# Performance work log

Hardware: AMD Instinct MI355X
Metric: run time of the kernel (lower is better)

Reference implementation:

```python
"""Two layers of a hybrid autoregressive decoder trunk with sandwich RMSNorm.

Layer 0 (even): one combined input projection feeds two parallel head groups:
  A = sliding-window GQA (window 128, banded blocks) with ALiBi and per-head sinks,
  B = causal multi-scale pooling mixer (trailing windows 2/4/8/16, cumsum form).
  Each branch is gated by SiLU of its own gate columns; the gated outputs are
  concatenated into one output projection.
Layer 1 (odd): Conformer convolution module (GLU -> causal depthwise conv k=31 ->
  channel LayerNorm -> swish), gated by a SiLU path, then output projection.
Each layer: x <- x + RMSNorm_post(mixer(RMSNorm_pre(x))).

Inputs: x (BATCH, SEQ, D_MODEL) float32 plus parameters. Output: (BATCH, SEQ, D_MODEL).
"""
import jax, jax.numpy as jnp
from jax import lax
import numpy as np

D_MODEL = 1024
BATCH = 4
SEQ = 8192
DEPTH = 2

HEAD_DIM = 64
Q_HEADS = 8
KV_HEADS = 2
GROUP = Q_HEADS // KV_HEADS
ATTN_WIDTH = Q_HEADS * HEAD_DIM
KV_WIDTH = KV_HEADS * HEAD_DIM
WINDOW = 128
BLOCK = 128
POOL_WIDTH = D_MODEL - ATTN_WIDTH
POOL_WINDOWS = (2, 4, 8, 16)
POOL_GROUPS = len(POOL_WINDOWS)
POOL_GC = POOL_WIDTH // POOL_GROUPS
EVEN_IN = ATTN_WIDTH + 2 * KV_WIDTH + ATTN_WIDTH + POOL_WIDTH + POOL_WIDTH
EVEN_MIX = ATTN_WIDTH + POOL_WIDTH
CONV_WIDTH = D_MODEL
CONV_K = 31
ODD_IN = 3 * CONV_WIDTH
EPS = 1e-6
NEG = -1e30
N_EVEN = (DEPTH + 1) // 2
N_ODD = DEPTH // 2


def rms_norm(x, g):
    xf = x.astype(jnp.float32)
    y = xf * lax.rsqrt(jnp.mean(xf * xf, axis=-1, keepdims=True) + EPS)
    return (y * g.astype(jnp.float32)).astype(x.dtype)


def alibi_slopes(n):
    return jnp.exp2(-8.0 * jnp.arange(1, n + 1, dtype=jnp.float32) / n)


def sliding_window_attention(q, k, v, sinks):
    B, S, _ = q.shape
    nb = S // BLOCK
    q = q.reshape(B, nb, BLOCK, KV_HEADS, GROUP, HEAD_DIM)
    k = k.reshape(B, nb, BLOCK, KV_HEADS, HEAD_DIM)
    v = v.reshape(B, nb, BLOCK, KV_HEADS, HEAD_DIM)
    kpad = jnp.zeros_like(k[:, :1])
    vpad = jnp.zeros_like(v[:, :1])
    kk = jnp.concatenate([jnp.concatenate([kpad, k[:, :-1]], axis=1), k], axis=2)
    vv = jnp.concatenate([jnp.concatenate([vpad, v[:, :-1]], axis=1), v], axis=2)
    scores = jnp.einsum('bnqkgd,bnskd->bnkgqs', q, kk).astype(jnp.float32) * (HEAD_DIM ** -0.5)
    qi = jnp.arange(BLOCK)[:, None] + BLOCK
    sj = jnp.arange(2 * BLOCK)[None, :]
    dist = qi - sj
    key_pos = jnp.arange(nb)[:, None, None] * BLOCK + sj[None] - BLOCK
    valid = (dist >= 0)[None] & (dist < WINDOW)[None] & (key_pos >= 0)
    slopes = alibi_slopes(Q_HEADS).reshape(KV_HEADS, GROUP)
    bias = -slopes[:, :, None, None] * dist.astype(jnp.float32)
    scores = jnp.where(valid[None, :, None, None], scores + bias, NEG)
    sink = sinks.astype(jnp.float32).reshape(KV_HEADS, GROUP)[None, None, :, :, None, None]
    mx = jnp.maximum(jnp.max(scores, axis=-1, keepdims=True), sink)
    p = jnp.exp(scores - mx)
    p = p / (jnp.sum(p, axis=-1, keepdims=True) + jnp.exp(sink - mx))
    out = jnp.einsum('bnkgqs,bnskd->bnqkgd', p.astype(vv.dtype), vv)
    return out.reshape(B, S, ATTN_WIDTH)


def multiscale_pool(u, pool_w, pool_scale):
    B, S, _ = u.shape
    uf = u.astype(jnp.float32).reshape(B, S, POOL_GROUPS, POOL_GC)
    cs = jnp.concatenate([jnp.zeros_like(uf[:, :1]), jnp.cumsum(uf, axis=1)], axis=1)
    t = jnp.arange(S)[:, None]
    win = jnp.array(POOL_WINDOWS, dtype=jnp.int32)[None, :]
    lo = jnp.maximum(t + 1 - win, 0)
    cnt = (t + 1 - lo).astype(jnp.float32)
    lower = cs[:, lo, jnp.arange(POOL_GROUPS)[None, :]]
    pooled = (cs[:, 1:] - lower) / cnt[None, :, :, None] - uf
    y = jnp.einsum('bsgc,gcd->bsgd', pooled, pool_w.astype(jnp.float32))
    y = y * pool_scale.astype(jnp.float32).reshape(POOL_GROUPS, POOL_GC)
    return y.reshape(B, S, POOL_WIDTH).astype(u.dtype)


def even_mixer(h, w_in, sinks, pool_w, pool_scale, w_out):
    proj = h @ w_in
    splits = np.cumsum([ATTN_WIDTH, KV_WIDTH, KV_WIDTH, ATTN_WIDTH, POOL_WIDTH]).tolist()
    q, k, v, ga, u, gb = jnp.split(proj, splits, axis=-1)
    ya = sliding_window_attention(q, k, v, sinks).astype(h.dtype) * jax.nn.silu(ga)
    yb = multiscale_pool(u, pool_w, pool_scale) * jax.nn.silu(gb)
    return jnp.concatenate([ya, yb], axis=-1) @ w_out


def odd_mixer(h, w_in, dw_w, dw_b, ln_g, ln_b, w_out):
    proj = h @ w_in
    a, b, gate = jnp.split(proj, [CONV_WIDTH, 2 * CONV_WIDTH], axis=-1)
    glu = a * jax.nn.sigmoid(b)
    conv = lax.conv_general_dilated(
        glu, dw_w.astype(glu.dtype), window_strides=(1,), padding=[(CONV_K - 1, 0)],
        dimension_numbers=('NWC', 'WIO', 'NWC'), feature_group_count=CONV_WIDTH)
    cf = conv.astype(jnp.float32) + dw_b.astype(jnp.float32)
    mu = jnp.mean(cf, axis=-1, keepdims=True)
    var = jnp.mean(jnp.square(cf - mu), axis=-1, keepdims=True)
    cn = (cf - mu) * lax.rsqrt(var + EPS) * ln_g.astype(jnp.float32) + ln_b.astype(jnp.float32)
    y = jax.nn.silu(cn).astype(h.dtype) * jax.nn.silu(gate)
    return y @ w_out


def setup_inputs(seed: int = 0) -> dict:
    key = jax.random.key(seed)
    ks = jax.random.split(key, 16)
    f32 = jnp.float32
    nrm = lambda k, shape, s: jax.random.normal(k, shape, f32) * s
    return {
        'x': nrm(ks[0], (BATCH, SEQ, D_MODEL), 1.0),
        'pre_norm': 1.0 + nrm(ks[1], (DEPTH, D_MODEL), 0.05),
        'post_norm': 1.0 + nrm(ks[2], (DEPTH, D_MODEL), 0.05),
        'a_w_in': nrm(ks[3], (N_EVEN, D_MODEL, EVEN_IN), D_MODEL ** -0.5),
        'a_sinks': nrm(ks[4], (N_EVEN, Q_HEADS), 0.5),
        'b_pool_w': nrm(ks[5], (N_EVEN, POOL_GROUPS, POOL_GC, POOL_GC), POOL_GC ** -0.5),
        'b_pool_scale': 1.0 + nrm(ks[6], (N_EVEN, POOL_WIDTH), 0.1),
        'ab_w_out': nrm(ks[7], (N_EVEN, EVEN_MIX, D_MODEL), EVEN_MIX ** -0.5),
        'c_w_in': nrm(ks[8], (N_ODD, D_MODEL, ODD_IN), D_MODEL ** -0.5),
        'c_dw_w': nrm(ks[9], (N_ODD, CONV_K, 1, CONV_WIDTH), CONV_K ** -0.5),
        'c_dw_b': nrm(ks[10], (N_ODD, CONV_WIDTH), 0.02),
        'c_ln_g': 1.0 + nrm(ks[11], (N_ODD, CONV_WIDTH), 0.05),
        'c_ln_b': nrm(ks[12], (N_ODD, CONV_WIDTH), 0.02),
        'c_w_out': nrm(ks[13], (N_ODD, CONV_WIDTH, D_MODEL), CONV_WIDTH ** -0.5),
    }


def reference(x, pre_norm, post_norm, a_w_in, a_sinks, b_pool_w, b_pool_scale, ab_w_out,
              c_w_in, c_dw_w, c_dw_b, c_ln_g, c_ln_b, c_w_out):
    for layer in range(DEPTH):
        h = rms_norm(x, pre_norm[layer])
        if layer % 2 == 0:
            i = layer // 2
            y = even_mixer(h, a_w_in[i], a_sinks[i], b_pool_w[i], b_pool_scale[i], ab_w_out[i])
        else:
            i = layer // 2
            y = odd_mixer(h, c_w_in[i], c_dw_w[i], c_dw_b[i], c_ln_g[i], c_ln_b[i], c_w_out[i])
        x = x + rms_norm(y, post_norm[layer])
    return x
```

## Files before the change

### kernel.hip

```cpp
#include <hip/hip_runtime.h>
#include <hip/hip_cooperative_groups.h>
#include <cstdio>
#include <cstdint>
namespace cg = cooperative_groups;
#define N_LAUNCH_MODE 1
namespace pg8 {
#define PG8_LAS __attribute__((address_space(3)))
typedef unsigned short bf16_t;
typedef short bf16x8 __attribute__((ext_vector_type(8)));
typedef float f32x4 __attribute__((ext_vector_type(4)));
typedef unsigned u32x4 __attribute__((ext_vector_type(4)));
constexpr int BM = 256, BK = 64, HALF = 128, HTB = HALF * BK * 2  , STAGE_BYTES = 8 * HTB, NXCD = 8, WGM = 8;

__host__ __device__ __forceinline__ int lds_byte(int r, int c) { const int st = (r >> 4) * 2 + (c >> 5), rr = r & 15, cc = c & 31, ob = rr * 64 + cc * 2; return st * 1024 + (ob ^ (((ob >> 9) & 1) << 5)); }
__host__ __device__ __forceinline__ void stage_rc(int b, int& R, int& C) { const int st = b / 1024, sb = b % 1024, swz = sb ^ (((sb >> 9) & 1) << 5); R = (st >> 1) * 16 + swz / 64; C = (st & 1) * 32 + (swz % 64) / 2; }
__host__ __device__ __forceinline__ int perm32(int rho) { const int n = rho >> 4, i = rho & 15; return 8 * (i >> 2) + 4 * n + (i & 3); }

struct Unit { int pm, pn; };
struct Gemm { const bf16_t* A; const bf16_t* Bt; int M, N, K; };

struct StaticOrder {
    int nM, nN, nwg, G, c;
    __host__ __device__ void init(int M, int N, int G_, int c_) { nM = M / BM; nN = N / BM; nwg = nM * nN; G = G_; c = c_; }
    __host__ __device__ bool next(int i, Unit& u) const {
// ... 163 lines not shown
}

constexpr int BATCH = 4, SEQ = 8192, DM = 1024, TOK = BATCH * SEQ;
constexpr int P0W = 2304, P1W = 3072;
constexpr float EPS = 1e-6f, LOG2E = 1.4426950408889634f;
constexpr size_t MiB = 1u << 20;
constexpr size_t WS_WIN0 = 0, WS_WOUT0 = 5 * MiB, WS_WIN1 = 7 * MiB, WS_WOUT1 = 13 * MiB, WS_POOL = 15 * MiB;
constexpr size_t WS_H = 16 * MiB;
constexpr size_t WS_Y = 80 * MiB;
constexpr size_t WS_PROJ = 144 * MiB;
constexpr size_t WS_END = 336 * MiB;
constexpr int LDS_BYTES = 147456;
#ifndef N_LAUNCH_MODE
#define N_LAUNCH_MODE 1
#endif
constexpr int NPHASE = 9;

typedef unsigned short bf16;
typedef short bf16x8 __attribute__((ext_vector_type(8)));
typedef short s16x4 __attribute__((ext_vector_type(4)));
typedef float f32x16 __attribute__((ext_vector_type(16)));
typedef float f32x4 __attribute__((ext_vector_type(4)));
typedef float f32x2 __attribute__((ext_vector_type(2)));
typedef unsigned u32x4 __attribute__((ext_vector_type(4)));
typedef unsigned u32x2 __attribute__((ext_vector_type(2)));
typedef __bf16 bf16x2_t __attribute__((ext_vector_type(2)));

__device__ __forceinline__ float bflo(unsigned u) { return __uint_as_float(u << 16); }
__device__ __forceinline__ float bfhi(unsigned u) { return __uint_as_float(u & 0xffff0000u); }
__device__ __forceinline__ unsigned pk2(float lo, float hi) { f32x2 v = {lo, hi}; bf16x2_t b = __builtin_convertvector(v, bf16x2_t); return __builtin_bit_cast(unsigned, b); }
// ... 39 lines not shown
#pragma unroll
    for (int j = 0; j < 4; ++j) { const f32x4 xv = xr[64 * j]; const f32x4 gv = gp[64 * j]; x1[j] = xv + y[j] * r * gv;
        s2 += (x1[j].x * x1[j].x + x1[j].y * x1[j].y) + (x1[j].z * x1[j].z + x1[j].w * x1[j].w); }
    f32x4* xo = (f32x4*)x1row + lane;
#pragma unroll
    for (int j = 0; j < 4; ++j) xo[64 * j] = x1[j];
    if (hrow) {
        const float r2 = 1.0f / sqrtf(wave_sum(s2) * (1.f / DM) + EPS);
        const f32x4* gq = (const f32x4*)gpre + lane; u32x2* o8 = (u32x2*)hrow + lane;
#pragma unroll
        for (int j = 0; j < 4; ++j) { const f32x4 gv = gq[64 * j]; u32x2 o; o.x = pk2(x1[j].x * r2 * gv.x, x1[j].y * r2 * gv.y); o.y = pk2(x1[j].z * r2 * gv.z, x1[j].w * r2 * gv.w); o8[64 * j] = o; }
    }
}

constexpr int KS_LD = 72, VT_LD = 260, KS_BYTES = 256 * KS_LD * 2;
__device__ __forceinline__ void attn_unit(const bf16* __restrict__ proj, bf16* __restrict__ mix, const float* __restrict__ sinks, unsigned char* lds, int unit, int tid) {
    const int lane = tid & 63, wid = tid >> 6, r32 = lane & 31, hi = lane >> 5;
    const int kvh = unit & 1, n = (unit >> 1) & 63, b = unit >> 7;
    const long tok0 = (long)b * SEQ + n * 128;
    bf16* Ks = (bf16*)lds;
    bf16* Vt = (bf16*)(lds + KS_BYTES);
#pragma unroll
    for (int i = 0; i < 4; ++i) {
        const int id = i * 512 + tid, row = id >> 3, c = id & 7;
        u32x4 kv = {0u, 0u, 0u, 0u}, vv = {0u, 0u, 0u, 0u};
        if (n > 0 || row >= 128) {
            const bf16* src = proj + (tok0 - 128 + row) * P0W;
            kv = *(const u32x4*)(src + 512 + kvh * 64 + c * 8);
            vv = *(const u32x4*)(src + 640 + kvh * 64 + c * 8);
        }
        *(u32x4*)(Ks + row * KS_LD + c * 8) = kv;
        bf16* vd = Vt + (c * 8) * VT_LD + row;
        vd[0 * VT_LD] = (bf16)(vv.x & 0xffffu); vd[1 * VT_LD] = (bf16)(vv.x >> 16);
        vd[2 * VT_LD] = (bf16)(vv.y & 0xffffu); vd[3 * VT_LD] = (bf16)(vv.y >> 16);
        vd[4 * VT_LD] = (bf16)(vv.z & 0xffffu); vd[5 * VT_LD] = (bf16)(vv.z >> 16);
        vd[6 * VT_LD] = (bf16)(vv.w & 0xffffu); vd[7 * VT_LD] = (bf16)(vv.w >> 16);
    }
    __syncthreads();
    const int g = wid >> 1, qh = wid & 1, hq = kvh * 4 + g;
    const float slope2 = __builtin_amdgcn_exp2f(-(float)(hq + 1)) * LOG2E;
    const float sink2 = sinks[hq] * LOG2E;
    const float SC2 = 0.125f * LOG2E;
#pragma unroll 1
    for (int sub = 0; sub < 2; ++sub) {
        const int q0 = qh * 64 + sub * 32;
        const long tok = tok0 + q0 + r32;
        const bf16* qp = proj + tok * P0W + hq * 64 + hi * 8;
        bf16x8 qf[4];
#pragma unroll
        for (int ds = 0; ds < 4; ++ds) qf[ds] = *(const bf16x8*)(qp + ds * 16);
        f32x16 s[5];
#pragma unroll
        for (int kt = 0; kt < 5; ++kt) {
            f32x16 acc = {0.f, 0.f, 0.f, 0.f, 0.f, 0.f, 0.f, 0.f, 0.f, 0.f, 0.f, 0.f, 0.f, 0.f, 0.f, 0.f};
            const bf16* kp = Ks + (q0 + 32 * kt + r32) * KS_LD + hi * 8;
#pragma unroll
            for (int ds = 0; ds < 4; ++ds) acc = __builtin_amdgcn_mfma_f32_32x32x16_bf16(*(const bf16x8*)(kp + ds * 16), qf[ds], acc, 0, 0, 0);
            s[kt] = acc;
            __builtin_amdgcn_sched_barrier(0);
        }
        float mx = sink2;
        {
            int base_i = 128 + r32 - 4 * hi;
            int lo_i = (n > 0) ? (base_i - 128) : max(base_i - 128, 127 - q0 - 4 * hi);
            float sbf = slope2 * (float)base_i;
            asm volatile("" : "+v"(base_i), "+v"(lo_i), "+v"(sbf));
#pragma unroll
            for (int kt = 0; kt < 5; ++kt)
#pragma unroll
                for (int r = 0; r < 16; ++r) {
                    const int cc = 32 * kt + (r & 3) + 8 * (r >> 2);
                    const bool valid = (cc <= base_i) && (cc > lo_i);
                    const float bias = fmaf(slope2, (float)cc, -sbf);
                    const float v = valid ? fmaf(s[kt][r], SC2, bias) : -INFINITY;
                    s[kt][r] = v; mx = fmaxf(mx, v);
                }
        }
        mx = fmaxf(mx, __shfl_xor(mx, 32));
        float sum = 0.f;
#pragma unroll
        for (int kt = 0; kt < 5; ++kt)
#pragma unroll
            for (int r = 0; r < 16; ++r) { const float p = __builtin_amdgcn_exp2f(s[kt][r] - mx); s[kt][r] = p; sum += p; }
        sum += __shfl_xor(sum, 32);
        const float inv = 1.0f / (sum + __builtin_amdgcn_exp2f(sink2 - mx));
        f32x16 ot[2];
#pragma unroll
        for (int dt = 0; dt < 2; ++dt) ot[dt] = (f32x16){0.f, 0.f, 0.f, 0.f, 0.f, 0.f, 0.f, 0.f, 0.f, 0.f, 0.f, 0.f, 0.f, 0.f, 0.f, 0.f};
#pragma unroll
        for (int kt = 0; kt < 5; ++kt)
#pragma unroll
            for (int si = 0; si < 2; ++si) {
                u32x4 pw; pw.x = pk2(s[kt][8 * si + 0], s[kt][8 * si + 1]); pw.y = pk2(s[kt][8 * si + 2], s[kt][8 * si + 3]);
                pw.z = pk2(s[kt][8 * si + 4], s[kt][8 * si + 5]); pw.w = pk2(s[kt][8 * si + 6], s[kt][8 * si + 7]);
                const bf16x8 pf = __builtin_bit_cast(bf16x8, pw);
                const int kb = q0 + 32 * kt + 16 * si + 4 * hi;
#pragma unroll
                for (int dt = 0; dt < 2; ++dt) {
                    const bf16* vp = Vt + (dt * 32 + r32) * VT_LD + kb;
                    const s16x4 lo4 = *(const s16x4*)vp, hi4 = *(const s16x4*)(vp + 8);
                    const bf16x8 vf = {lo4[0], lo4[1], lo4[2], lo4[3], hi4[0], hi4[1], hi4[2], hi4[3]};
                    ot[dt] = __builtin_amdgcn_mfma_f32_32x32x16_bf16(vf, pf, ot[dt], 0, 0, 0);
                }
                __builtin_amdgcn_sched_barrier(0);
            }
        const bf16* gap = proj + tok * P0W + 768 + hq * 64;
        bf16* op = mix + tok * DM + hq * 64;
#pragma unroll
        for (int dt = 0; dt < 2; ++dt)
#pragma unroll
            for (int rg = 0; rg < 4; ++rg) {
                const int d = 32 * dt + 8 * rg + 4 * hi;
                const u32x2 gu = *(const u32x2*)(gap + d);
                u32x2 o;
                o.x = pk2(ot[dt][4 * rg + 0] * inv * silu(bflo(gu.x)), ot[dt][4 * rg + 1] * inv * silu(bfhi(gu.x)));
                o.y = pk2(ot[dt][4 * rg + 2] * inv * silu(bflo(gu.y)), ot[dt][4 * rg + 3] * inv * silu(bfhi(gu.y)));
                *(u32x2*)(op + d) = o;
            }
    }
    __syncthreads();
}

constexpr int U_LD = 128, PL_LD = 136, U_BYTES = 144 * U_LD * 2;
__device__ __forceinline__ void pool_unit(const bf16* __restrict__ proj, bf16* __restrict__ mix, const bf16* __restrict__ poolT, const float* __restrict__ pscale, unsigned char* lds, int unit, int tid) {
    const int lane = tid & 63, wid = tid >> 6, r32 = lane & 31, hi = lane >> 5;
    const int g = unit & 3, n = (unit >> 2) & 63, b = unit >> 8;
    const long tok0 = (long)b * SEQ + n * 128;
    bf16* U = (bf16*)lds;
    bf16* Pl = (bf16*)(lds + U_BYTES);
    for (int id = tid; id < 144 * 16; id += 512) {
        const int row = id >> 4, c = id & 15;
        u32x4 v = {0u, 0u, 0u, 0u};
        if (n > 0 || row >= 16) v = *(const u32x4*)(proj + (tok0 - 16 + row) * P0W + 1280 + g * 128 + c * 8);
        *(u32x4*)(U + row * U_LD + c * 8) = v;
    }
    __syncthreads();
    {
        const int cp = tid & 63, tg = tid >> 6, w = 2 << g;
#pragma unroll 1
        for (int tt = 0; tt < 16; ++tt) {
            const int t = tg * 16 + tt;
            float s0 = 0.f, s1 = 0.f;
            for (int i = 0; i < w; ++i) { const unsigned u = *(const unsigned*)(U + (16 + t - i) * U_LD + 2 * cp); s0 += bflo(u); s1 += bfhi(u); }
            const unsigned uc = *(const unsigned*)(U + (16 + t) * U_LD + 2 * cp);
            const int pos = n * 128 + t; const int cnt = (pos + 1 < w) ? (pos + 1) : w; const float ic = 1.0f / (float)cnt;
            *(unsigned*)(Pl + t * PL_LD + 2 * cp) = pk2(s0 * ic - bflo(uc), s1 * ic - bfhi(uc));
        }
    }
    __syncthreads();
    const int tt = wid >> 1, dbase = (wid & 1) * 64;
    const long tok = tok0 + tt * 32 + r32;
#pragma unroll
    for (int dti = 0; dti < 2; ++dti) {
        const int dt0 = dbase + dti * 32;
        f32x16 acc = {0.f, 0.f, 0.f, 0.f, 0.f, 0.f, 0.f, 0.f, 0.f, 0.f, 0.f, 0.f, 0.f, 0.f, 0.f, 0.f};
        const bf16* ap = poolT + (size_t)(g * 128 + dt0 + r32) * 128 + hi * 8;
        const bf16* bp = Pl + (tt * 32 + r32) * PL_LD + hi * 8;
#pragma unroll
        for (int ks = 0; ks < 8; ++ks) acc = __builtin_amdgcn_mfma_f32_32x32x16_bf16(*(const bf16x8*)(ap + ks * 16), *(const bf16x8*)(bp + ks * 16), acc, 0, 0, 0);
        const bf16* gbp = proj + tok * P0W + 1792 + g * 128 + dt0;
        bf16* op = mix + tok * DM + 512 + g * 128 + dt0;
        const float* scp = pscale + g * 128 + dt0;
#pragma unroll
        for (int rg = 0; rg < 4; ++rg) {
            const int d = 8 * rg + 4 * hi;
            const u32x2 gu = *(const u32x2*)(gbp + d);
            const f32x4 sc = *(const f32x4*)(scp + d);
            u32x2 o;
            o.x = pk2(acc[4 * rg + 0] * sc.x * silu(bflo(gu.x)), acc[4 * rg + 1] * sc.y * silu(bfhi(gu.x)));
            o.y = pk2(acc[4 * rg + 2] * sc.z * silu(bflo(gu.y)), acc[4 * rg + 3] * sc.w * silu(bfhi(gu.y)));
            *(u32x2*)(op + d) = o;
        }
    }
    __syncthreads();
}

namespace pg8 {
struct EpiGlu {
    static constexpr bool PERM = true, AFTER_DRAIN = false;
    bf16_t* O;
    __device__ __forceinline__ void operator()(const f32x4 (&acc)[2][2][4][2], const Unit& u, int wr, int wc, int fr, int fq) const {
        const int row0 = u.pm * BM + wr * 64 + fr;
        if (u.pn < 8) {
            const int col0 = u.pn * 128 + wc * 32 + 8 * fq;
#pragma unroll
            for (int ai = 0; ai < 2; ++ai)
// ... 16 lines not shown
#pragma unroll
                    for (int bj = 0; bj < 2; ++bj) {
                        const f32x4 v0 = acc[ai][bj][m][0], v1 = acc[ai][bj][m][1];
                        u32x4 w;
                        w.x = ::pk2(::silu(v0[0]), ::silu(v0[1])); w.y = ::pk2(::silu(v0[2]), ::silu(v0[3]));
                        w.z = ::pk2(::silu(v1[0]), ::silu(v1[1])); w.w = ::pk2(::silu(v1[2]), ::silu(v1[3]));
                        *(u32x4*)(rowp + bj * HALF) = w;
                    }
                }
        }
    }
};
}

constexpr int GLW = 2048;
__device__ __forceinline__ void conv_phase(const bf16* __restrict__ gl, bf16* __restrict__ z, const float* __restrict__ dww, const float* __restrict__ dwb,
                                          const float* __restrict__ lng, const float* __restrict__ lnb, unsigned char* lds, int bid, int G, int tid) {
    const int lane = tid & 63, wid = tid >> 6;
    float* red = (float*)lds;
    float* stat = (float*)(lds + 1024);
    const int c0 = 2 * tid;
    float w0[31], w1[31];
#pragma unroll
    for (int k = 0; k < 31; ++k) { const f32x2* wp = (const f32x2*)(dww + k * 1024); const f32x2 w = wp[tid]; w0[k] = w.x; w1[k] = w.y; }
#pragma unroll 1
    for (int unit = bid; unit < TOK / 16; unit += G) {
    const long tok0 = (long)unit * 16; const int p0 = (int)(tok0 & (SEQ - 1));
    const unsigned* gbase = (const unsigned*)(gl + tok0 * GLW) + tid;
    unsigned* zbase = (unsigned*)(z + tok0 * DM) + tid;
    asm volatile("" : "+v"(gbase), "+v"(zbase));
    float acc0[16], acc1[16];
    { const f32x2 bb = *(const f32x2*)(dwb + c0);
#pragma unroll
      for (int t = 0; t < 16; ++t) { acc0[t] = bb.x; acc1[t] = bb.y; } }
#pragma unroll
    for (int j = 0; j < 46; ++j) {
        float x0 = 0.f, x1 = 0.f;
        if (p0 + j >= 30) { const unsigned u = gbase[(j - 30) * (GLW / 2)]; x0 = bflo(u); x1 = bfhi(u); }
#pragma unroll
        for (int t = 0; t < 16; ++t) { const int k = j - t; if (k >= 0 && k <= 30) { acc0[t] = fmaf(x0, w0[k], acc0[t]); acc1[t] = fmaf(x1, w1[k], acc1[t]); } }
        if ((j & 7) == 7) __builtin_amdgcn_sched_barrier(0);
    }
    {
        float v[32];
#pragma unroll
        for (int t = 0; t < 16; ++t) { const float a0 = acc0[t], a1 = acc1[t]; v[2 * t] = a0 + a1; v[2 * t + 1] = a0 * a0 + a1 * a1; }
#pragma unroll
        for (int step = 0; step < 5; ++step) {
            const int half = 16 >> step; const bool up = (lane >> step) & 1;
#pragma unroll
            for (int i = 0; i < half; ++i) { const float va = v[i], vb = v[i + half]; const float send = up ? va : vb; const float keep = up ? vb : va; v[i] = keep + __shfl_xor(send, 1 << step); }
        }
        v[0] += __shfl_xor(v[0], 32);
        const int idx = ((lane & 1) << 4) | ((lane & 2) << 2) | (lane & 4) | ((lane & 8) >> 2) | ((lane & 16) >> 4);
        if (lane < 32) red[wid * 32 + idx] = v[0];
    }
    __syncthreads();
    if (tid < 16) {
        float s1 = 0.f, s2 = 0.f;
#pragma unroll
        for (int w = 0; w < 8; ++w) { s1 += red[w * 32 + 2 * tid]; s2 += red[w * 32 + 2 * tid + 1]; }
        const float mu = s1 * (1.f / 1024.f); float var = s2 * (1.f / 1024.f) - mu * mu; var = var > 0.f ? var : 0.f;
        stat[2 * tid] = mu; stat[2 * tid + 1] = 1.0f / sqrtf(var + EPS);
    }
    __syncthreads();
    const f32x2 gg = *(const f32x2*)(lng + c0), bb2 = *(const f32x2*)(lnb + c0);
#pragma unroll
    for (int t = 0; t < 16; ++t) {
        const float mu = stat[2 * t], rs = stat[2 * t + 1];
        const float cn0 = (acc0[t] - mu) * rs * gg.x + bb2.x, cn1 = (acc1[t] - mu) * rs * gg.y + bb2.y;
        const unsigned ug = gbase[t * (GLW / 2) + 512];
        zbase[t * (DM / 2)] = pk2(silu(cn0) * bflo(ug), silu(cn1) * bfhi(ug));
        if ((t & 3) == 3) __builtin_amdgcn_sched_barrier(0);
    }
    __syncthreads();
    }
}

struct Args { const float* in[14]; float* out; unsigned char* ws; int ph_lo, ph_hi; };
__global__ void __launch_bounds__(512, 2) fwd_kernel(Args a) {
    extern __shared__ __attribute__((aligned(16))) unsigned char lds[];
    cg::grid_group grid = cg::this_grid();
    const int tid = threadIdx.x, lane = tid & 63, wid = __builtin_amdgcn_readfirstlane(tid >> 6);
    const int G = gridDim.x, bid = blockIdx.x;
    const int gw = bid * 8 + wid, NGW = G * 8;
    const int lo = a.ph_lo, hi = a.ph_hi;
    unsigned char* ws = a.ws;
    const float* x = a.in[0]; const float* pre_norm = a.in[1]; const float* post_norm = a.in[2];
    bf16* Win0 = (bf16*)(ws + WS_WIN0); bf16* Wout0 = (bf16*)(ws + WS_WOUT0); bf16* Win1 = (bf16*)(ws + WS_WIN1); bf16* Wout1 = (bf16*)(ws + WS_WOUT1); bf16* PoolT = (bf16*)(ws + WS_POOL);
    bf16* Hb = (bf16*)(ws + WS_H); bf16* Yb = (bf16*)(ws + WS_Y); bf16* Pb = (bf16*)(ws + WS_PROJ);
    PG8_LAS unsigned char* lds3 = (PG8_LAS unsigned char*)lds;
#define IN(k) (lo <= (k) && (k) < hi)
#define SEAM(k) do { if (IN(k) && IN((k) + 1)) grid.sync(); } while (0)

    if (IN(0)) {
        float* scr = (float*)(lds + wid * 16384);
        constexpr int I_IN0 = 16 * 72, I_OUT = 16 * 32, I_IN1 = 16 * 96, I_POOL = 32;
        constexpr int NITEMS = I_IN0 + I_OUT + I_IN1 + I_OUT + I_POOL;
        for (int it = gw; it < NITEMS; it += NGW) {
            int r = it;
            if (r < I_IN0) { transpose_item(a.in[3], 1024, P0W, Win0, 0, scr, r, lane); continue; } r -= I_IN0;
            if (r < I_OUT) { transpose_item(a.in[7], 1024, 1024, Wout0, 0, scr, r, lane); continue; } r -= I_OUT;
            if (r < I_IN1) { const int n0 = 32 * (r % 96);
                const int d0 = (n0 < 2048) ? (((n0 & 1023) >> 7) * 256 + (n0 >> 10) * 128 + (n0 & 127)) : n0;
                transpose_item(a.in[8], 1024, P1W, Win1, d0 - n0, scr, r, lane); continue; } r -= I_IN1;
            if (r < I_OUT) { transpose_item(a.in[13], 1024, 1024, Wout1, 0, scr, r, lane); continue; } r -= I_OUT;
            { const int gi = r >> 3; transpose_item(a.in[5] + gi * 16384, 128, 128, PoolT + gi * 16384, 0, scr, r & 7, lane); }
        }
        for (int m = gw; m < TOK; m += NGW) norm_row_bf16(x + (size_t)m * DM, pre_norm, Hb + (size_t)m * DM, lane);
    }
    SEAM(0);
    if (IN(1)) {
        pg8::Gemm g{Hb, Win0, TOK, P0W, DM}; pg8::StaticOrder S; S.init(TOK, P0W, G, bid);
        pg8::EpiBf16<0> E{Pb, P0W, nullptr, 0, 0, 1.f};
        pg8::gemm_phase<pg8::EpiBf16<0>, pg8::StaticOrder, true, true>(lds3, g, S, E);
    }
    SEAM(1);
    if (IN(2)) {
        __syncthreads();
#ifndef SKIP_ATTN
        for (int u = bid; u < 512; u += G) attn_unit(Pb, Hb, a.in[4], lds, u, tid);
#endif
#ifndef SKIP_POOL
        for (int u = bid; u < 1024; u += G) pool_unit(Pb, Hb, PoolT, a.in[6], lds, u, tid);
#endif
    }
    SEAM(2);
    if (IN(3)) {
        pg8::Gemm g{Hb, Wout0, TOK, DM, DM}; pg8::StaticOrder S; S.init(TOK, DM, G, bid);
        pg8::EpiBf16<0> E{Yb, DM, nullptr, 0, 0, 1.f};
        pg8::gemm_phase<pg8::EpiBf16<0>, pg8::StaticOrder, true, true>(lds3, g, S, E);
    }
    SEAM(3);
    if (IN(4)) {
        for (int m = gw; m < TOK; m += NGW) resid_row(x + (size_t)m * DM, Yb + (size_t)m * DM, post_norm, pre_norm + DM, a.out + (size_t)m * DM, Hb + (size_t)m * DM, lane);
    }
    SEAM(4);
    if (IN(5)) {
        pg8::Gemm g{Hb, Win1, TOK, P1W, DM}; pg8::StaticOrder S; S.init(TOK, P1W, G, bid);
        pg8::EpiGlu E{Pb};
        pg8::gemm_phase<pg8::EpiGlu, pg8::StaticOrder, true, true>(lds3, g, S, E);
    }
    SEAM(5);
    if (IN(6)) {
        __syncthreads();
#ifndef SKIP_CONV
        conv_phase(Pb, Hb, a.in[9], a.in[10], a.in[11], a.in[12], lds, bid, G, tid);
#endif
    }
    SEAM(6);
    if (IN(7)) {
        pg8::Gemm g{Hb, Wout1, TOK, DM, DM}; pg8::StaticOrder S; S.init(TOK, DM, G, bid);
        pg8::EpiBf16<0> E{Yb, DM, nullptr, 0, 0, 1.f};
        pg8::gemm_phase<pg8::EpiBf16<0>, pg8::StaticOrder, true, true>(lds3, g, S, E);
    }
    SEAM(7);
    if (IN(8)) {
        for (int m = gw; m < TOK; m += NGW) resid_row(a.out + (size_t)m * DM, Yb + (size_t)m * DM, post_norm + DM, nullptr, a.out + (size_t)m * DM, nullptr, lane);
    }
#undef IN
#undef SEAM
}

extern "C" void kernel_launch(void* const* d_in, const int* in_sizes, int n_in, void* d_out, int out_size, void* d_ws, size_t ws_size, hipStream_t stream) {
    static int grid = 0;
    if (grid == 0) {
// ... 27 lines not shown
```

Baseline: 1.115 ms.

## Prefetch next attention/pool unit into registers and restructure conv accumulation

```diff
diff --git a/kernel.hip b/kernel.hip
--- a/kernel.hip
+++ b/kernel.hip
@@ -201,6 +201,33 @@
 #ifndef N_LAUNCH_MODE
 #define N_LAUNCH_MODE 1
 #endif
+#ifndef REP0
+#define REP0 1
+#endif
+#ifndef REP1
+#define REP1 1
+#endif
+#ifndef REP2
+#define REP2 1
+#endif
+#ifndef REP3
+#define REP3 1
+#endif
+#ifndef REP4
+#define REP4 1
+#endif
+#ifndef REP5
+#define REP5 1
+#endif
+#ifndef REP6
+#define REP6 1
+#endif
+#ifndef REP7
+#define REP7 1
+#endif
+#ifndef CONV_REP
+#define CONV_REP 1
+#endif
 constexpr int NPHASE = 9;
 
 typedef unsigned short bf16;
@@ -270,162 +297,208 @@
 }
 
 constexpr int KS_LD = 72, VT_LD = 260, KS_BYTES = 256 * KS_LD * 2;
-__device__ __forceinline__ void attn_unit(const bf16* __restrict__ proj, bf16* __restrict__ mix, const float* __restrict__ sinks, unsigned char* lds, int unit, int tid) {
-    const int lane = tid & 63, wid = tid >> 6, r32 = lane & 31, hi = lane >> 5;
+struct KVRegs { u32x4 k[4], v[4]; };
+__device__ __forceinline__ void attn_load(const bf16* __restrict__ proj, int unit, int tid, KVRegs& R) {
     const int kvh = unit & 1, n = (unit >> 1) & 63, b = unit >> 7;
     const long tok0 = (long)b * SEQ + n * 128;
-    bf16* Ks = (bf16*)lds;
-    bf16* Vt = (bf16*)(lds + KS_BYTES);
 #pragma unroll
     for (int i = 0; i < 4; ++i) {
         const int id = i * 512 + tid, row = id >> 3, c = id & 7;
-        u32x4 kv = {0u, 0u, 0u, 0u}, vv = {0u, 0u, 0u, 0u};
-        if (n > 0 || row >= 128) {
-            const bf16* src = proj + (tok0 - 128 + row) * P0W;
-            kv = *(const u32x4*)(src + 512 + kvh * 64 + c * 8);
-            vv = *(const u32x4*)(src + 640 + kvh * 64 + c * 8);
-        }
-        *(u32x4*)(Ks + row * KS_LD + c * 8) = kv;
+        const bool ok = (n > 0) || (i >= 2);
+        const bf16* src = proj + (ok ? (tok0 - 128 + row) : tok0) * P0W + kvh * 64 + c * 8;
+        const u32x4 kv = *(const u32x4*)(src + 512), vv = *(const u32x4*)(src + 640);
+        R.k[i] = ok ? kv : (u32x4){0u, 0u, 0u, 0u}; R.v[i] = ok ? vv : (u32x4){0u, 0u, 0u, 0u};
+    }
+}
+__device__ __forceinline__ void attn_store(unsigned char* lds, int tid, const KVRegs& R) {
+    bf16* Ks = (bf16*)lds; bf16* Vt = (bf16*)(lds + KS_BYTES);
+#pragma unroll
+    for (int i = 0; i < 4; ++i) {
+        const int id = i * 512 + tid, row = id >> 3, c = id & 7;
+        *(u32x4*)(Ks + row * KS_LD + c * 8) = R.k[i];
+        const u32x4 vv = R.v[i];
         bf16* vd = Vt + (c * 8) * VT_LD + row;
         vd[0 * VT_LD] = (bf16)(vv.x & 0xffffu); vd[1 * VT_LD] = (bf16)(vv.x >> 16);
         vd[2 * VT_LD] = (bf16)(vv.y & 0xffffu); vd[3 * VT_LD] = (bf16)(vv.y >> 16);
         vd[4 * VT_LD] = (bf16)(vv.z & 0xffffu); vd[5 * VT_LD] = (bf16)(vv.z >> 16);
         vd[6 * VT_LD] = (bf16)(vv.w & 0xffffu); vd[7 * VT_LD] = (bf16)(vv.w >> 16);
     }
-    __syncthreads();
-    const int g = wid >> 1, qh = wid & 1, hq = kvh * 4 + g;
-    const float slope2 = __builtin_amdgcn_exp2f(-(float)(hq + 1)) * LOG2E;
-    const float sink2 = sinks[hq] * LOG2E;
+}
+__device__ __forceinline__ void attn_phase(const bf16* __restrict__ proj, bf16* __restrict__ mix, const float* __restrict__ sinks, unsigned char* lds, int bid, int G, int tid) {
+    const int lane = tid & 63, wid = tid >> 6, r32 = lane & 31, hi = lane >> 5;
+    const bf16* Ks = (const bf16*)lds; const bf16* Vt = (const bf16*)(lds + KS_BYTES);
+    const int g = wid >> 1, qh = wid & 1;
     const float SC2 = 0.125f * LOG2E;
+    KVRegs R;
+    int unit = bid;
+    if (unit < 512) attn_load(proj, unit, tid, R);
 #pragma unroll 1
-    for (int sub = 0; sub < 2; ++sub) {
-        const int q0 = qh * 64 + sub * 32;
-        const long tok = tok0 + q0 + r32;
-        const bf16* qp = proj + tok * P0W + hq * 64 + hi * 8;
+    for (; unit < 512; unit += G) {
+        const int kvh = unit & 1, n = (unit >> 1) & 63, b = unit >> 7;
+        const long tok0 = (long)b * SEQ + n * 128;
+        const int hq = kvh * 4 + g;
+        const float slope2 = __builtin_amdgcn_exp2f(-(float)(hq + 1)) * LOG2E;
+        const float sink2 = sinks[hq] * LOG2E;
         bf16x8 qf[4];
-#pragma unroll
-        for (int ds = 0; ds < 4; ++ds) qf[ds] = *(const bf16x8*)(qp + ds * 16);
-        f32x16 s[5];
-#pragma unroll
-        for (int kt = 0; kt < 5; ++kt) {
-            f32x16 acc = {0.f, 0.f, 0.f, 0.f, 0.f, 0.f, 0.f, 0.f, 0.f, 0.f, 0.f, 0.f, 0.f, 0.f, 0.f, 0.f};
-            const bf16* kp = Ks + (q0 + 32 * kt + r32) * KS_LD + hi * 8;
-#pragma unroll
-            for (int ds = 0; ds < 4; ++ds) acc = __builtin_amdgcn_mfma_f32_32x32x16_bf16(*(const bf16x8*)(kp + ds * 16), qf[ds], acc, 0, 0, 0);
-            s[kt] = acc;
-            __builtin_amdgcn_sched_barrier(0);
-        }
-        float mx = sink2;
-        {
-            int base_i = 128 + r32 - 4 * hi;
-            int lo_i = (n > 0) ? (base_i - 128) : max(base_i - 128, 127 - q0 - 4 * hi);
-            float sbf = slope2 * (float)base_i;
-            asm volatile("" : "+v"(base_i), "+v"(lo_i), "+v"(sbf));
-#pragma unroll
-            for (int kt = 0; kt < 5; ++kt)
-#pragma unroll
-                for (int r = 0; r < 16; ++r) {
-                    const int cc = 32 * kt + (r & 3) + 8 * (r >> 2);
-                    const bool valid = (cc <= base_i) && (cc > lo_i);
-                    const float bias = fmaf(slope2, (float)cc, -sbf);
-                    const float v = valid ? fmaf(s[kt][r], SC2, bias) : -INFINITY;
-                    s[kt][r] = v; mx = fmaxf(mx, v);
-                }
-        }
-        mx = fmaxf(mx, __shfl_xor(mx, 32));
-        float sum = 0.f;
-#pragma unroll
-        for (int kt = 0; kt < 5; ++kt)
-#pragma unroll
-            for (int r = 0; r < 16; ++r) { const float p = __builtin_amdgcn_exp2f(s[kt][r] - mx); s[kt][r] = p; sum += p; }
-        sum += __shfl_xor(sum, 32);
-        const float inv = 1.0f / (sum + __builtin_amdgcn_exp2f(sink2 - mx));
-        f32x16 ot[2];
-#pragma unroll
-        for (int dt = 0; dt < 2; ++dt) ot[dt] = (f32x16){0.f, 0.f, 0.f, 0.f, 0.f, 0.f, 0.f, 0.f, 0.f, 0.f, 0.f, 0.f, 0.f, 0.f, 0.f, 0.f};
-#pragma unroll
-        for (int kt = 0; kt < 5; ++kt)
-#pragma unroll
-            for (int si = 0; si < 2; ++si) {
-                u32x4 pw; pw.x = pk2(s[kt][8 * si + 0], s[kt][8 * si + 1]); pw.y = pk2(s[kt][8 * si + 2], s[kt][8 * si + 3]);
-                pw.z = pk2(s[kt][8 * si + 4], s[kt][8 * si + 5]); pw.w = pk2(s[kt][8 * si + 6], s[kt][8 * si + 7]);
-                const bf16x8 pf = __builtin_bit_cast(bf16x8, pw);
-                const int kb = q0 + 32 * kt + 16 * si + 4 * hi;
-#pragma unroll
-                for (int dt = 0; dt < 2; ++dt) {
-                    const bf16* vp = Vt + (dt * 32 + r32) * VT_LD + kb;
-                    const s16x4 lo4 = *(const s16x4*)vp, hi4 = *(const s16x4*)(vp + 8);
-                    const bf16x8 vf = {lo4[0], lo4[1], lo4[2], lo4[3], hi4[0], hi4[1], hi4[2], hi4[3]};
-                    ot[dt] = __builtin_amdgcn_mfma_f32_32x32x16_bf16(vf, pf, ot[dt], 0, 0, 0);
-                }
+        { const bf16* qp = proj + (tok0 + qh * 64 + r32) * P0W + hq * 64 + hi * 8;
+#pragma unroll
+          for (int ds = 0; ds < 4; ++ds) qf[ds] = *(const bf16x8*)(qp + ds * 16); }
+        attn_store(lds, tid, R);
+        __syncthreads();
+        if (unit + G < 512) attn_load(proj, unit + G, tid, R);
+#pragma unroll
+        for (int sub = 0; sub < 2; ++sub) {
+            const int q0 = qh * 64 + sub * 32;
+            const long tok = tok0 + q0 + r32;
+            u32x2 gu[8];
+            { const bf16* gap = proj + tok * P0W + 768 + hq * 64 + 4 * hi;
+#pragma unroll
+              for (int i = 0; i < 8; ++i) gu[i] = *(const u32x2*)(gap + 8 * i); }
+            bf16x8 qn[4];
+            if (sub == 0) { const bf16* qp = proj + (tok + 32) * P0W + hq * 64 + hi * 8;
+#pragma unroll
+                for (int ds = 0; ds < 4; ++ds) qn[ds] = *(const bf16x8*)(qp + ds * 16); }
+            f32x16 s[5];
+#pragma unroll
+            for (int kt = 0; kt < 5; ++kt) {
+                f32x16 acc = {0.f, 0.f, 0.f, 0.f, 0.f, 0.f, 0.f, 0.f, 0.f, 0.f, 0.f, 0.f, 0.f, 0.f, 0.f, 0.f};
+                const bf16* kp = Ks + (q0 + 32 * kt + r32) * KS_LD + hi * 8;
+#pragma unroll
+                for (int ds = 0; ds < 4; ++ds) acc = __builtin_amdgcn_mfma_f32_32x32x16_bf16(*(const bf16x8*)(kp + ds * 16), qf[ds], acc, 0, 0, 0);
+                s[kt] = acc;
                 __builtin_amdgcn_sched_barrier(0);
             }
-        const bf16* gap = proj + tok * P0W + 768 + hq * 64;
-        bf16* op = mix + tok * DM + hq * 64;
-#pragma unroll
-        for (int dt = 0; dt < 2; ++dt)
-#pragma unroll
-            for (int rg = 0; rg < 4; ++rg) {
-                const int d = 32 * dt + 8 * rg + 4 * hi;
-                const u32x2 gu = *(const u32x2*)(gap + d);
-                u32x2 o;
-                o.x = pk2(ot[dt][4 * rg + 0] * inv * silu(bflo(gu.x)), ot[dt][4 * rg + 1] * inv * silu(bfhi(gu.x)));
-                o.y = pk2(ot[dt][4 * rg + 2] * inv * silu(bflo(gu.y)), ot[dt][4 * rg + 3] * inv * silu(bfhi(gu.y)));
-                *(u32x2*)(op + d) = o;
+            float mx = sink2;
+            {
+                int base_i = 128 + r32 - 4 * hi;
+                int lo_i = (n > 0) ? (base_i - 128) : max(base_i - 128, 127 - q0 - 4 * hi);
+                float sbf = slope2 * (float)base_i;
+                asm volatile("" : "+v"(base_i), "+v"(lo_i), "+v"(sbf));
+#pragma unroll
+                for (int kt = 0; kt < 5; ++kt)
+#pragma unroll
+                    for (int r = 0; r < 16; ++r) {
+                        const int cc = 32 * kt + (r & 3) + 8 * (r >> 2);
+                        const bool valid = (cc <= base_i) && (cc > lo_i);
+                        const float bias = fmaf(slope2, (float)cc, -sbf);
+                        const float v = valid ? fmaf(s[kt][r], SC2, bias) : -INFINITY;
+                        s[kt][r] = v; mx = fmaxf(mx, v);
+                    }
             }
-    }
-    __syncthreads();
+            mx = fmaxf(mx, __shfl_xor(mx, 32));
+            float sum = 0.f;
+#pragma unroll
+            for (int kt = 0; kt < 5; ++kt)
+#pragma unroll
+                for (int r = 0; r < 16; ++r) { const float p = __builtin_amdgcn_exp2f(s[kt][r] - mx); s[kt][r] = p; sum += p; }
+            sum += __shfl_xor(sum, 32);
+            const float inv = 1.0f / (sum + __builtin_amdgcn_exp2f(sink2 - mx));
+            f32x16 ot[2];
+#pragma unroll
+            for (int dt = 0; dt < 2; ++dt) ot[dt] = (f32x16){0.f, 0.f, 0.f, 0.f, 0.f, 0.f, 0.f, 0.f, 0.f, 0.f, 0.f, 0.f, 0.f, 0.f, 0.f, 0.f};
+#pragma unroll
+            for (int kt = 0; kt < 5; ++kt)
+#pragma unroll
+                for (int si = 0; si < 2; ++si) {
+                    u32x4 pw; pw.x = pk2(s[kt][8 * si + 0], s[kt][8 * si + 1]); pw.y = pk2(s[kt][8 * si + 2], s[kt][8 * si + 3]);
+                    pw.z = pk2(s[kt][8 * si + 4], s[kt][8 * si + 5]); pw.w = pk2(s[kt][8 * si + 6], s[kt][8 * si + 7]);
+                    const bf16x8 pf = __builtin_bit_cast(bf16x8, pw);
+                    const int kb = q0 + 32 * kt + 16 * si + 4 * hi;
+#pragma unroll
+                    for (int dt = 0; dt < 2; ++dt) {
+                        const bf16* vp = Vt + (dt * 32 + r32) * VT_LD + kb;
+                        const s16x4 lo4 = *(const s16x4*)vp, hi4 = *(const s16x4*)(vp + 8);
+                        const bf16x8 vf = {lo4[0], lo4[1], lo4[2], lo4[3], hi4[0], hi4[1], hi4[2], hi4[3]};
+                        ot[dt] = __builtin_amdgcn_mfma_f32_32x32x16_bf16(vf, pf, ot[dt], 0, 0, 0);
+                    }
+                    __builtin_amdgcn_sched_barrier(0);
+                }
+            bf16* op = mix + tok * DM + hq * 64 + 4 * hi;
+#pragma unroll
+            for (int dt = 0; dt < 2; ++dt)
+#pragma unroll
+                for (int rg = 0; rg < 4; ++rg) {
+                    const u32x2 gv = gu[4 * dt + rg];
+                    u32x2 o;
+                    o.x = pk2(ot[dt][4 * rg + 0] * inv * silu(bflo(gv.x)), ot[dt][4 * rg + 1] * inv * silu(bfhi(gv.x)));
+                    o.y = pk2(ot[dt][4 * rg + 2] * inv * silu(bflo(gv.y)), ot[dt][4 * rg + 3] * inv * silu(bfhi(gv.y)));
+                    *(u32x2*)(op + 32 * dt + 8 * rg) = o;
+                }
+            if (sub == 0) {
+#pragma unroll
+                for (int ds = 0; ds < 4; ++ds) qf[ds] = qn[ds];
+            }
+        }
+        __syncthreads();
+    }
 }
 
 constexpr int U_LD = 128, PL_LD = 136, U_BYTES = 144 * U_LD * 2;
-__device__ __forceinline__ void pool_unit(const bf16* __restrict__ proj, bf16* __restrict__ mix, const bf16* __restrict__ poolT, const float* __restrict__ pscale, unsigned char* lds, int unit, int tid) {
-    const int lane = tid & 63, wid = tid >> 6, r32 = lane & 31, hi = lane >> 5;
+struct URegs { u32x4 v[5]; };
+__device__ __forceinline__ void pool_load(const bf16* __restrict__ proj, int unit, int tid, URegs& R) {
     const int g = unit & 3, n = (unit >> 2) & 63, b = unit >> 8;
     const long tok0 = (long)b * SEQ + n * 128;
+#pragma unroll
+    for (int i = 0; i < 5; ++i) {
+        const int id = i * 512 + tid, row = id >> 4, c = id & 15;
+        if (i < 4 || tid < 256) {
+            const bool ok = (n > 0) || (row >= 16);
+            const u32x4 v = *(const u32x4*)(proj + (ok ? (tok0 - 16 + row) : tok0) * P0W + 1280 + g * 128 + c * 8);
+            R.v[i] = ok ? v : (u32x4){0u, 0u, 0u, 0u};
+        }
+    }
+}
+__device__ __forceinline__ void pool_phase(const bf16* __restrict__ proj, bf16* __restrict__ mix, const bf16* __restrict__ poolT, const float* __restrict__ pscale, unsigned char* lds, int bid, int G, int tid) {
+    const int lane = tid & 63, wid = tid >> 6, r32 = lane & 31, hi = lane >> 5;
     bf16* U = (bf16*)lds;
     bf16* Pl = (bf16*)(lds + U_BYTES);
-    for (int id = tid; id < 144 * 16; id += 512) {
-        const int row = id >> 4, c = id & 15;
-        u32x4 v = {0u, 0u, 0u, 0u};
-        if (n > 0 || row >= 16) v = *(const u32x4*)(proj + (tok0 - 16 + row) * P0W + 1280 + g * 128 + c * 8);
-        *(u32x4*)(U + row * U_LD + c * 8) = v;
-    }
-    __syncthreads();
-    {
-        const int cp = tid & 63, tg = tid >> 6, w = 2 << g;
+    URegs R;
+    int unit = bid;
+    if (unit < 1024) pool_load(proj, unit, tid, R);
 #pragma unroll 1
-        for (int tt = 0; tt < 16; ++tt) {
-            const int t = tg * 16 + tt;
-            float s0 = 0.f, s1 = 0.f;
-            for (int i = 0; i < w; ++i) { const unsigned u = *(const unsigned*)(U + (16 + t - i) * U_LD + 2 * cp); s0 += bflo(u); s1 += bfhi(u); }
-            const unsigned uc = *(const unsigned*)(U + (16 + t) * U_LD + 2 * cp);
-            const int pos = n * 128 + t; const int cnt = (pos + 1 < w) ? (pos + 1) : w; const float ic = 1.0f / (float)cnt;
-            *(unsigned*)(Pl + t * PL_LD + 2 * cp) = pk2(s0 * ic - bflo(uc), s1 * ic - bfhi(uc));
+    for (; unit < 1024; unit += G) {
+        const int g = unit & 3, n = (unit >> 2) & 63, b = unit >> 8;
+        const long tok0 = (long)b * SEQ + n * 128;
+#pragma unroll
+        for (int i = 0; i < 5; ++i) { const int id = i * 512 + tid, row = id >> 4, c = id & 15; if (i < 4 || tid < 256) *(u32x4*)(U + row * U_LD + c * 8) = R.v[i]; }
+        __syncthreads();
+        if (unit + G < 1024) pool_load(proj, unit + G, tid, R);
+        const int tt = wid >> 1, dbase = (wid & 1) * 64;
+        const long tok = tok0 + tt * 32 + r32;
+        u32x2 gu[8]; f32x4 sc[8];
+        { const bf16* gbp = proj + tok * P0W + 1792 + g * 128 + dbase + 4 * hi; const float* scp = pscale + g * 128 + dbase + 4 * hi;
+#pragma unroll
+          for (int i = 0; i < 8; ++i) { gu[i] = *(const u32x2*)(gbp + 8 * i); sc[i] = *(const f32x4*)(scp + 8 * i); } }
+        {
+            const int cp = tid & 63, tg = tid >> 6, w = 2 << g;
+#pragma unroll 1
+            for (int t2 = 0; t2 < 16; ++t2) {
+                const int t = tg * 16 + t2;
+                float s0 = 0.f, s1 = 0.f;
+                for (int i = 0; i < w; ++i) { const unsigned u = *(const unsigned*)(U + (16 + t - i) * U_LD + 2 * cp); s0 += bflo(u); s1 += bfhi(u); }
+                const unsigned uc = *(const unsigned*)(U + (16 + t) * U_LD + 2 * cp);
+                const int pos = n * 128 + t; const int cnt = (pos + 1 < w) ? (pos + 1) : w; const float ic = 1.0f / (float)cnt;
+                *(unsigned*)(Pl + t * PL_LD + 2 * cp) = pk2(s0 * ic - bflo(uc), s1 * ic - bfhi(uc));
+            }
         }
-    }
-    __syncthreads();
-    const int tt = wid >> 1, dbase = (wid & 1) * 64;
-    const long tok = tok0 + tt * 32 + r32;
-#pragma unroll
-    for (int dti = 0; dti < 2; ++dti) {
-        const int dt0 = dbase + dti * 32;
-        f32x16 acc = {0.f, 0.f, 0.f, 0.f, 0.f, 0.f, 0.f, 0.f, 0.f, 0.f, 0.f, 0.f, 0.f, 0.f, 0.f, 0.f};
-        const bf16* ap = poolT + (size_t)(g * 128 + dt0 + r32) * 128 + hi * 8;
-        const bf16* bp = Pl + (tt * 32 + r32) * PL_LD + hi * 8;
-#pragma unroll
-        for (int ks = 0; ks < 8; ++ks) acc = __builtin_amdgcn_mfma_f32_32x32x16_bf16(*(const bf16x8*)(ap + ks * 16), *(const bf16x8*)(bp + ks * 16), acc, 0, 0, 0);
-        const bf16* gbp = proj + tok * P0W + 1792 + g * 128 + dt0;
-        bf16* op = mix + tok * DM + 512 + g * 128 + dt0;
-        const float* scp = pscale + g * 128 + dt0;
-#pragma unroll
-        for (int rg = 0; rg < 4; ++rg) {
-            const int d = 8 * rg + 4 * hi;
-            const u32x2 gu = *(const u32x2*)(gbp + d);
-            const f32x4 sc = *(const f32x4*)(scp + d);
-            u32x2 o;
-            o.x = pk2(acc[4 * rg + 0] * sc.x * silu(bflo(gu.x)), acc[4 * rg + 1] * sc.y * silu(bfhi(gu.x)));
-            o.y = pk2(acc[4 * rg + 2] * sc.z * silu(bflo(gu.y)), acc[4 * rg + 3] * sc.w * silu(bfhi(gu.y)));
-            *(u32x2*)(op + d) = o;
+        __syncthreads();
+#pragma unroll
+        for (int dti = 0; dti < 2; ++dti) {
+            const int dt0 = dbase + dti * 32;
+            f32x16 acc = {0.f, 0.f, 0.f, 0.f, 0.f, 0.f, 0.f, 0.f, 0.f, 0.f, 0.f, 0.f, 0.f, 0.f, 0.f, 0.f};
+            const bf16* ap = poolT + (size_t)(g * 128 + dt0 + r32) * 128 + hi * 8;
+            const bf16* bp = Pl + (tt * 32 + r32) * PL_LD + hi * 8;
+#pragma unroll
+            for (int ks = 0; ks < 8; ++ks) acc = __builtin_amdgcn_mfma_f32_32x32x16_bf16(*(const bf16x8*)(ap + ks * 16), *(const bf16x8*)(bp + ks * 16), acc, 0, 0, 0);
+            bf16* op = mix + tok * DM + 512 + g * 128 + dt0 + 4 * hi;
+#pragma unroll
+            for (int rg = 0; rg < 4; ++rg) {
+                const u32x2 gv = gu[4 * dti + rg]; const f32x4 sv = sc[4 * dti + rg];
+                u32x2 o;
+                o.x = pk2(acc[4 * rg + 0] * sv.x * silu(bflo(gv.x)), acc[4 * rg + 1] * sv.y * silu(bfhi(gv.x)));
+                o.y = pk2(acc[4 * rg + 2] * sv.z * silu(bflo(gv.y)), acc[4 * rg + 3] * sv.w * silu(bfhi(gv.y)));
+                *(u32x2*)(op + 8 * rg) = o;
+            }
         }
     }
     __syncthreads();
@@ -472,37 +545,42 @@
 }
 
 constexpr int GLW = 2048;
+template <bool CHECK> __device__ __forceinline__ void conv_accum(f32x2 (&acc)[16], const f32x2 (&w)[31], const unsigned* gbase, int p0) {
+#pragma unroll
+    for (int j = 0; j < 46; ++j) {
+        f32x2 x = {0.f, 0.f};
+        if (!CHECK || p0 + j >= 30) { const unsigned u = gbase[(j - 30) * (GLW / 2)]; x = (f32x2){bflo(u), bfhi(u)}; }
+#pragma unroll
+        for (int t = 0; t < 16; ++t) { const int k = j - t; if (k >= 0 && k <= 30) acc[t] = __builtin_elementwise_fma(x, w[k], acc[t]); }
+    }
+}
 __device__ __forceinline__ void conv_phase(const bf16* __restrict__ gl, bf16* __restrict__ z, const float* __restrict__ dww, const float* __restrict__ dwb,
                                           const float* __restrict__ lng, const float* __restrict__ lnb, unsigned char* lds, int bid, int G, int tid) {
     const int lane = tid & 63, wid = tid >> 6;
     float* red = (float*)lds;
     float* stat = (float*)(lds + 1024);
-    const int c0 = 2 * tid;
-    float w0[31], w1[31];
-#pragma unroll
-    for (int k = 0; k < 31; ++k) { const f32x2* wp = (const f32x2*)(dww + k * 1024); const f32x2 w = wp[tid]; w0[k] = w.x; w1[k] = w.y; }
+    f32x2 w[31];
+#pragma unroll
+    for (int k = 0; k < 31; ++k) { const f32x2* wp = (const f32x2*)(dww + k * 1024); w[k] = wp[tid]; }
+    const f32x2 bias = ((const f32x2*)dwb)[tid], gg = ((const f32x2*)lng)[tid], bb2 = ((const f32x2*)lnb)[tid];
 #pragma unroll 1
-    for (int unit = bid; unit < TOK / 16; unit += G) {
+    for (int unit_ = bid; unit_ < CONV_REP * (TOK / 16); unit_ += G) {
+    const int unit = unit_ % (TOK / 16);
     const long tok0 = (long)unit * 16; const int p0 = (int)(tok0 & (SEQ - 1));
     const unsigned* gbase = (const unsigned*)(gl + tok0 * GLW) + tid;
     unsigned* zbase = (unsigned*)(z + tok0 * DM) + tid;
     asm volatile("" : "+v"(gbase), "+v"(zbase));
-    float acc0[16], acc1[16];
-    { const f32x2 bb = *(const f32x2*)(dwb + c0);
-#pragma unroll
-      for (int t = 0; t < 16; ++t) { acc0[t] = bb.x; acc1[t] = bb.y; } }
-#pragma unroll
-    for (int j = 0; j < 46; ++j) {
-        float x0 = 0.f, x1 = 0.f;
-        if (p0 + j >= 30) { const unsigned u = gbase[(j - 30) * (GLW / 2)]; x0 = bflo(u); x1 = bfhi(u); }
-#pragma unroll
-        for (int t = 0; t < 16; ++t) { const int k = j - t; if (k >= 0 && k <= 30) { acc0[t] = fmaf(x0, w0[k], acc0[t]); acc1[t] = fmaf(x1, w1[k], acc1[t]); } }
-        if ((j & 7) == 7) __builtin_amdgcn_sched_barrier(0);
-    }
+    f32x2 acc[16];
+#pragma unroll
+    for (int t = 0; t < 16; ++t) acc[t] = bias;
+    if (p0 >= 32) conv_accum<false>(acc, w, gbase, p0); else conv_accum<true>(acc, w, gbase, p0);
+    unsigned ug[16];
+#pragma unroll
+    for (int t = 0; t < 16; ++t) ug[t] = gbase[t * (GLW / 2) + 512];
     {
         float v[32];
 #pragma unroll
-        for (int t = 0; t < 16; ++t) { const float a0 = acc0[t], a1 = acc1[t]; v[2 * t] = a0 + a1; v[2 * t + 1] = a0 * a0 + a1 * a1; }
+        for (int t = 0; t < 16; ++t) { const float a0 = acc[t].x, a1 = acc[t].y; v[2 * t] = a0 + a1; v[2 * t + 1] = a0 * a0 + a1 * a1; }
 #pragma unroll
         for (int step = 0; step < 5; ++step) {
             const int half = 16 >> step; const bool up = (lane >> step) & 1;
@@ -517,22 +595,19 @@
     if (tid < 16) {
         float s1 = 0.f, s2 = 0.f;
 #pragma unroll
-        for (int w = 0; w < 8; ++w) { s1 += red[w * 32 + 2 * tid]; s2 += red[w * 32 + 2 * tid + 1]; }
+        for (int ww = 0; ww < 8; ++ww) { s1 += red[ww * 32 + 2 * tid]; s2 += red[ww * 32 + 2 * tid + 1]; }
         const float mu = s1 * (1.f / 1024.f); float var = s2 * (1.f / 1024.f) - mu * mu; var = var > 0.f ? var : 0.f;
         stat[2 * tid] = mu; stat[2 * tid + 1] = 1.0f / sqrtf(var + EPS);
     }
     __syncthreads();
-    const f32x2 gg = *(const f32x2*)(lng + c0), bb2 = *(const f32x2*)(lnb + c0);
 #pragma unroll
     for (int t = 0; t < 16; ++t) {
         const float mu = stat[2 * t], rs = stat[2 * t + 1];
-        const float cn0 = (acc0[t] - mu) * rs * gg.x + bb2.x, cn1 = (acc1[t] - mu) * rs * gg.y + bb2.y;
-        const unsigned ug = gbase[t * (GLW / 2) + 512];
-        zbase[t * (DM / 2)] = pk2(silu(cn0) * bflo(ug), silu(cn1) * bfhi(ug));
-        if ((t & 3) == 3) __builtin_amdgcn_sched_barrier(0);
+        const float cn0 = (acc[t].x - mu) * rs * gg.x + bb2.x, cn1 = (acc[t].y - mu) * rs * gg.y + bb2.y;
+        zbase[t * (DM / 2)] = pk2(silu(cn0) * bflo(ug[t]), silu(cn1) * bfhi(ug[t]));
+    }
     }
     __syncthreads();
-    }
 }
 
 struct Args { const float* in[14]; float* out; unsigned char* ws; int ph_lo, ph_hi; };
@@ -551,7 +626,7 @@
 #define IN(k) (lo <= (k) && (k) < hi)
 #define SEAM(k) do { if (IN(k) && IN((k) + 1)) grid.sync(); } while (0)
 
-    if (IN(0)) {
+    if (IN(0)) _Pragma("unroll") for (int rp_ = 0; rp_ < REP0; ++rp_) {
         float* scr = (float*)(lds + wid * 16384);
         constexpr int I_IN0 = 16 * 72, I_OUT = 16 * 32, I_IN1 = 16 * 96, I_POOL = 32;
         constexpr int NITEMS = I_IN0 + I_OUT + I_IN1 + I_OUT + I_POOL;
@@ -568,46 +643,40 @@
         for (int m = gw; m < TOK; m += NGW) norm_row_bf16(x + (size_t)m * DM, pre_norm, Hb + (size_t)m * DM, lane);
     }
     SEAM(0);
-    if (IN(1)) {
+    if (IN(1)) _Pragma("unroll") for (int rp_ = 0; rp_ < REP1; ++rp_) {
         pg8::Gemm g{Hb, Win0, TOK, P0W, DM}; pg8::StaticOrder S; S.init(TOK, P0W, G, bid);
         pg8::EpiBf16<0> E{Pb, P0W, nullptr, 0, 0, 1.f};
         pg8::gemm_phase<pg8::EpiBf16<0>, pg8::StaticOrder, true, true>(lds3, g, S, E);
     }
     SEAM(1);
-    if (IN(2)) {
+    if (IN(2)) _Pragma("unroll") for (int rp_ = 0; rp_ < REP2; ++rp_) {
         __syncthreads();
-#ifndef SKIP_ATTN
-        for (int u = bid; u < 512; u += G) attn_unit(Pb, Hb, a.in[4], lds, u, tid);
-#endif
-#ifndef SKIP_POOL
-        for (int u = bid; u < 1024; u += G) pool_unit(Pb, Hb, PoolT, a.in[6], lds, u, tid);
-#endif
+        attn_phase(Pb, Hb, a.in[4], lds, bid, G, tid);
+        pool_phase(Pb, Hb, PoolT, a.in[6], lds, bid, G, tid);
     }
     SEAM(2);
-    if (IN(3)) {
+    if (IN(3)) _Pragma("unroll") for (int rp_ = 0; rp_ < REP3; ++rp_) {
         pg8::Gemm g{Hb, Wout0, TOK, DM, DM}; pg8::StaticOrder S; S.init(TOK, DM, G, bid);
         pg8::EpiBf16<0> E{Yb, DM, nullptr, 0, 0, 1.f};
         pg8::gemm_phase<pg8::EpiBf16<0>, pg8::StaticOrder, true, true>(lds3, g, S, E);
     }
     SEAM(3);
-    if (IN(4)) {
+    if (IN(4)) _Pragma("unroll") for (int rp_ = 0; rp_ < REP4; ++rp_) {
         for (int m = gw; m < TOK; m += NGW) resid_row(x + (size_t)m * DM, Yb + (size_t)m * DM, post_norm, pre_norm + DM, a.out + (size_t)m * DM, Hb + (size_t)m * DM, lane);
     }
     SEAM(4);
-    if (IN(5)) {
+    if (IN(5)) _Pragma("unroll") for (int rp_ = 0; rp_ < REP5; ++rp_) {
         pg8::Gemm g{Hb, Win1, TOK, P1W, DM}; pg8::StaticOrder S; S.init(TOK, P1W, G, bid);
         pg8::EpiGlu E{Pb};
         pg8::gemm_phase<pg8::EpiGlu, pg8::StaticOrder, true, true>(lds3, g, S, E);
     }
     SEAM(5);
-    if (IN(6)) {
+    if (IN(6)) _Pragma("unroll") for (int rp_ = 0; rp_ < REP6; ++rp_) {
         __syncthreads();
-#ifndef SKIP_CONV
         conv_phase(Pb, Hb, a.in[9], a.in[10], a.in[11], a.in[12], lds, bid, G, tid);
-#endif
     }
     SEAM(6);
-    if (IN(7)) {
+    if (IN(7)) _Pragma("unroll") for (int rp_ = 0; rp_ < REP7; ++rp_) {
         pg8::Gemm g{Hb, Wout1, TOK, DM, DM}; pg8::StaticOrder S; S.init(TOK, DM, G, bid);
         pg8::EpiBf16<0> E{Yb, DM, nullptr, 0, 0, 1.f};
         pg8::gemm_phase<pg8::EpiBf16<0>, pg8::StaticOrder, true, true>(lds3, g, S, E);
```

Result: faster. 1.043 ms (-6.5%).
